# Performance work log

Measured on AMD Instinct MI355X. Metric: run time of the kernel, lower is better.

Reference implementation:

```python
"""Hybrid decoder trunk (Hymba-style parallel head groups) with two causal token mixers.

Each layer is a single mixer sub-layer with DeepNorm post-normalisation and adaLN conditioning:
    shift, scale, gate = split(SiLU(c) @ W_ada + b_ada)
    h   = x * (1 + scale) + shift                           # modulated (already normalised) stream
    P   = h @ W_in  -> [uA | vA | zA | q | k | vB | zB]     # single combined input projection
    yA  = chunked gMLP spatial gating unit (8 groups, 128-position causal chunks)
    yB  = stick-breaking attention (8 heads, strictly causal, 128-query blocks)
    y   = concat(SiLU(zA) * yA, SiLU(zB) * yB) @ W_out       # single output projection
    x   = LayerNorm(alpha * x + gate * y),  alpha = (2*DEPTH)^(1/4)
Inputs: x (BATCH, SEQ, D_MODEL) f32, c (BATCH, D_MODEL) f32, per-layer weights stacked on a DEPTH axis.
Output: (BATCH, SEQ, D_MODEL).
"""
import math
import jax, jax.numpy as jnp
from jax import lax
import numpy as np

D_MODEL = 1024
BATCH = 8
SEQ = 2048
DEPTH = 1

D_MIX = D_MODEL
D_A = D_MIX // 2
D_B = D_MIX - D_A
N_GROUPS_A = 8
GROUP_DIM_A = D_A // N_GROUPS_A
HEAD_DIM = 64
N_HEADS_B = D_B // HEAD_DIM
CHUNK = 128
Q_BLOCK = 128
D_IN_PROJ = 3 * D_A + 4 * D_B
LN_EPS = 1e-5
DEEPNORM_ALPHA = (2.0 * DEPTH) ** 0.25
DEEPNORM_BETA = (8.0 * DEPTH) ** -0.25


def layer_norm(x, g, b):
    xf = x.astype(jnp.float32)
    mu = jnp.mean(xf, axis=-1, keepdims=True)
    var = jnp.mean(jnp.square(xf - mu), axis=-1, keepdims=True)
    y = (xf - mu) * lax.rsqrt(var + LN_EPS) * g.astype(jnp.float32) + b.astype(jnp.float32)
    return y.astype(x.dtype)


def chunked_sgu(u, v, ln_g, ln_b, w_s, b_s):
    """gMLP spatial gating within causal chunks of CHUNK positions.
    u, v: (B, S, D_A) after GELU; w_s: (G, CHUNK, CHUNK); b_s: (G, CHUNK)."""
    bsz, seq, _ = u.shape
    n_chunks = seq // CHUNK
    v = layer_norm(v, ln_g, ln_b)
    v = v.reshape(bsz, n_chunks, CHUNK, N_GROUPS_A, GROUP_DIM_A)
    causal = jnp.tril(jnp.ones((CHUNK, CHUNK), dtype=bool))
    w = jnp.where(causal[None], w_s, 0.0).astype(v.dtype)
    mixed = jnp.einsum('gts,bnsgc->bntgc', w, v) + b_s.T[None, None, :, :, None]
    return u * mixed.reshape(bsz, seq, D_A)


def stick_breaking_attention(q, k, v):
    """Strictly causal stick-breaking attention.
    q, k, v: (B, H, S, Dh). A[t,s] = sigmoid(z_ts) * prod_{s<j<t} (1 - sigmoid(z_tj))."""
    bsz, n_heads, seq, dh = q.shape
    n_blocks = seq // Q_BLOCK
    scale = 1.0 / math.sqrt(dh)
    q_blocks = q.reshape(bsz, n_heads, n_blocks, Q_BLOCK, dh).transpose(2, 0, 1, 3, 4)
    s_pos = jnp.arange(seq)

    def one_block(args):
        qb, blk = args
        z = jnp.einsum('bhtd,bhsd->bhts', qb, k).astype(jnp.float32) * scale
        t_pos = blk * Q_BLOCK + jnp.arange(Q_BLOCK)
        causal = s_pos[None, :] < t_pos[:, None]
        log_beta = jax.nn.log_sigmoid(z)
        log_1m_beta = jnp.where(causal, -jax.nn.softplus(z), 0.0)
        log_stick = lax.cumsum(log_1m_beta, axis=3, reverse=True) - log_1m_beta
        a = jnp.where(causal, jnp.exp(log_beta + log_stick), 0.0).astype(v.dtype)
        return jnp.einsum('bhts,bhsd->bhtd', a, v)

    out = lax.map(one_block, (q_blocks, jnp.arange(n_blocks)))
    return out.transpose(1, 0, 3, 2, 4).reshape(bsz, seq, n_heads * dh)


def setup_inputs(seed: int = 0) -> dict:
    key = jax.random.key(seed)
    ks = jax.random.split(key, 12)
    f32 = jnp.float32
    x = jax.random.normal(ks[0], (BATCH, SEQ, D_MODEL), f32)
    c = jax.random.normal(ks[1], (BATCH, D_MODEL), f32)
    w_ada = jax.random.normal(ks[2], (DEPTH, D_MODEL, 3 * D_MODEL), f32) * (0.5 * D_MODEL ** -0.5)
    b_ada = jax.random.normal(ks[3], (DEPTH, 3 * D_MODEL), f32) * 0.02
    w_in = jax.random.normal(ks[4], (DEPTH, D_MODEL, D_IN_PROJ), f32) * D_MODEL ** -0.5
    sgu_ln_g = 1.0 + 0.05 * jax.random.normal(ks[5], (DEPTH, D_A), f32)
    sgu_ln_b = 0.02 * jax.random.normal(ks[6], (DEPTH, D_A), f32)
    w_spatial = jax.random.normal(ks[7], (DEPTH, N_GROUPS_A, CHUNK, CHUNK), f32) * CHUNK ** -0.5
    b_spatial = 1.0 + 0.1 * jax.random.normal(ks[8], (DEPTH, N_GROUPS_A, CHUNK), f32)
    w_out = jax.random.normal(ks[9], (DEPTH, D_MIX, D_MODEL), f32) * (DEEPNORM_BETA * D_MIX ** -0.5)
    ln_g = 1.0 + 0.05 * jax.random.normal(ks[10], (DEPTH, D_MODEL), f32)
    ln_b = 0.02 * jax.random.normal(ks[11], (DEPTH, D_MODEL), f32)
    return {"x": x, "c": c, "w_ada": w_ada, "b_ada": b_ada, "w_in": w_in,
            "sgu_ln_g": sgu_ln_g, "sgu_ln_b": sgu_ln_b, "w_spatial": w_spatial,
            "b_spatial": b_spatial, "w_out": w_out, "ln_g": ln_g, "ln_b": ln_b}


def reference(x, c, w_ada, b_ada, w_in, sgu_ln_g, sgu_ln_b, w_spatial, b_spatial, w_out, ln_g, ln_b):
    bsz, seq, _ = x.shape
    split_points = np.cumsum([D_A, D_A, D_A, D_B, D_B, D_B])
    silu_c = jax.nn.silu(c)
    for layer in range(DEPTH):
        mod = silu_c @ w_ada[layer] + b_ada[layer]
        shift, scale, gate = jnp.split(mod, 3, axis=-1)
        h = x * (1.0 + scale[:, None, :]) + shift[:, None, :]

        proj = h @ w_in[layer]
        u_a, v_a, z_a, q, k, v_b, z_b = jnp.split(proj, split_points, axis=-1)

        y_a = chunked_sgu(jax.nn.gelu(u_a), jax.nn.gelu(v_a), sgu_ln_g[layer], sgu_ln_b[layer],
                          w_spatial[layer], b_spatial[layer])

        def heads(t):
            return t.reshape(bsz, seq, N_HEADS_B, HEAD_DIM).transpose(0, 2, 1, 3)
        y_b = stick_breaking_attention(heads(q), heads(k), heads(v_b))

        y = jnp.concatenate([jax.nn.silu(z_a) * y_a, jax.nn.silu(z_b) * y_b], axis=-1)
        y = y @ w_out[layer]

        x = layer_norm(DEEPNORM_ALPHA * x + gate[:, None, :] * y, ln_g[layer], ln_b[layer])
    return x
```

## Files before the change

### kernel.hip

```cpp
#include <hip/hip_runtime.h>
#include <hip/hip_cooperative_groups.h>
#include <cstdint>
#include <cstdio>
namespace cg = cooperative_groups;

#ifndef MODE
#define MODE 0
#endif

typedef unsigned short bf16_t;
typedef short bf16x8 __attribute__((ext_vector_type(8)));
typedef _Float16 f16x8 __attribute__((ext_vector_type(8)));
typedef float f32x4 __attribute__((ext_vector_type(4)));
typedef float f32x16 __attribute__((ext_vector_type(16)));
typedef unsigned u32x2 __attribute__((ext_vector_type(2)));
typedef unsigned u32x4 __attribute__((ext_vector_type(4)));

constexpr int D_MODEL = 1024, BATCH = 8, SEQ = 2048, NTOK = BATCH * SEQ;
constexpr int NPROJ = 3584, CHUNK = 128, NGRP = 8, NHEAD = 8;
constexpr int C_U = 0, C_V = 512, C_ZA = 1024, C_Q = 1536, C_K = 2048, C_VB = 2560, C_ZB = 3072;
constexpr float LN_EPS = 1e-5f;
constexpr float ALPHA = 1.189207115002721f;
constexpr float LOG2E = 1.4426950408889634f;
constexpr float QSCALE = 0.125f * LOG2E;
// ... 207 lines not shown
            const f32x4 h0 = x0[u] * (1.0f + sc0) + sh0, h1 = x1[u] * (1.0f + sc1) + sh1;
            u32x4 o; o[0] = cvt_pk_bf16(h0[0], h0[1]); o[1] = cvt_pk_bf16(h0[2], h0[3]); o[2] = cvt_pk_bf16(h1[0], h1[1]); o[3] = cvt_pk_bf16(h1[2], h1[3]);
            *(u32x4*)(hb + e) = o; } }
    }
}

constexpr int BM = 256, BK = 64, HALF = 128, NXCD = 8, WGM = 8, HT = HALF * BK;
__device__ __forceinline__ int lds_byte(int r, int c) { int st = (r >> 4) * 2 + (c >> 5), rr = r & 15, cc = c & 31, ob = rr * 64 + cc * 2; return st * 1024 + (ob ^ (((ob >> 9) & 1) << 5)); }
__device__ __forceinline__ void stage_rc(int b, int& R, int& C) { int st = b / 1024, sb = b % 1024, swz = sb ^ (((sb >> 9) & 1) << 5); R = (st >> 1) * 16 + swz / 64; C = (st & 1) * 32 + (swz % 64) / 2; }

struct TileOrder {
    int nM, nN, nwg, G, c;
    __device__ void init(int M, int N, int G_, int c_) { nM = M / BM; nN = N / BM; nwg = nM * nN; G = G_; c = c_; }
    __device__ bool next(int i, int& pm, int& pn) const { const long L = (long)i * G + c; if (L >= nwg) return false; map((int)L, pm, pn); return true; }
    __device__ void map(int L, int& pm, int& pn) const {
        int wgid = L; { const int q = nwg / NXCD, r = nwg % NXCD, xcd = wgid % NXCD, off = wgid / NXCD; wgid = (xcd < r ? xcd * (q + 1) : r * (q + 1) + (xcd - r) * q) + off; }
        const int nig = WGM * nN, gid = wgid / nig, fm = gid * WGM, gsz = (nM - fm) < WGM ? (nM - fm) : WGM;
        pm = fm + ((wgid % nig) % gsz); pn = (wgid % nig) / gsz;
    }
};

struct GUnit { int pm, pn, half, hsel; };
constexpr int HTB = HALF * BK * 2;
template <class Epi, class Sched>
__device__ __forceinline__ void gemm_phase(LAS unsigned char* lds, const bf16_t* __restrict__ Ag, const bf16_t* __restrict__ Btg, const Sched& S, const Epi& E) {
    constexpr int K = D_MODEL, nt = K / BK;
    int gtx = threadIdx.x; asm volatile("" : "+v"(gtx));
    const int wid = __builtin_amdgcn_readfirstlane(gtx >> 6), lane = gtx & 63, wr = wid >> 2, wc = wid & 3, fr = lane & 15, fq = lane >> 4;
    unsigned voff[2], voffB[2];
#pragma unroll
    for (int i = 0; i < 2; ++i) { int R, C; stage_rc(gtx * 16 + i * 8192, R, C); voff[i] = (unsigned)(R * K + C) * 2u;
        const int rho = R & 31, nn = rho >> 4, ii = rho & 15, p32 = 8 * (ii >> 2) + 4 * nn + (ii & 3);
        const int Rg = Epi::PERM ? ((R >> 5) * 64 + p32) : R;
        voffB[i] = (unsigned)(Rg * K + C) * 2u; }
    constexpr size_t bstep = Epi::PERM ? (size_t)32 * K * 2 : (size_t)HALF * K * 2;
    constexpr size_t kstep = (size_t)(BK * 2), hstep = (size_t)HALF * K * 2, tstep = 2 * hstep;
    const unsigned ldsw = (unsigned)wid * 1024u;
    const int aoff = lds_byte(wr * 64 + fr, fq * 8), boff = lds_byte(wc * 32 + fr, fq * 8);
#define PG8_SA(b, h) (((b) * 2 + (h)) * HTB)
#define PG8_SB(b, h) ((4 + (b) * 2 + (h)) * HTB)
#define PG8_STAGE_(bufoff, gbase, vo) do { _Pragma("unroll") for (int _i = 0; _i < 2; ++_i) \
        __builtin_amdgcn_global_load_lds((const unsigned*)((const char*)(gbase) + (vo)[_i]), (LAS unsigned*)(lds + (bufoff) + ldsw + _i * 8192), 16, 0, 0); } while (0)
#define PG8_STAGE(bufoff, gbase) PG8_STAGE_(bufoff, gbase, voff)
#define PG8_STAGEB(bufoff, gbase, h) PG8_STAGE_(bufoff, (gbase) + (h) * bstep, voffB)
#define PG8_LDA(dst, b, h) do { _Pragma("unroll") for (int m = 0; m < 4; ++m) _Pragma("unroll") for (int k = 0; k < 2; ++k) dst[m][k] = *(const LAS bf16x8*)(lds + PG8_SA(b, h) + aoff + m * 2048 + k * 1024); } while (0)
#define PG8_LDB(dst, b, h) do { _Pragma("unroll") for (int n = 0; n < 2; ++n) _Pragma("unroll") for (int k = 0; k < 2; ++k) dst[n][k] = *(const LAS bf16x8*)(lds + PG8_SB(b, h) + boff + n * 2048 + k * 1024); } while (0)
#define PG8_MMA(ai, bj, At, Bt) do { __builtin_amdgcn_s_setprio(1); _Pragma("unroll") for (int m = 0; m < 4; ++m) _Pragma("unroll") for (int n = 0; n < 2; ++n) _Pragma("unroll") for (int k = 0; k < 2; ++k) \
        acc[ai][bj][m][n] = __builtin_amdgcn_mfma_f32_16x16x32_bf16(Bt[n][k], At[m][k], acc[ai][bj][m][n], 0, 0, 0); __builtin_amdgcn_s_setprio(0); } while (0)
#define PG8_WAIT_V(n) asm volatile("s_waitcnt vmcnt(" #n ")" ::: "memory")
#define PG8_WAIT_L(n) asm volatile("s_waitcnt lgkmcnt(" #n ")" ::: "memory")
#define PG8_BAR __builtin_amdgcn_s_barrier()
#define PG8_SCHED __builtin_amdgcn_sched_barrier(0)
    GUnit cur, nxt; int ui = 0;
    if (!S.next(0, cur)) return;
    f32x4 acc[2][2][4][2];
#pragma unroll
    for (int a = 0; a < 2; ++a)
#pragma unroll
        for (int b = 0; b < 2; ++b)
#pragma unroll
            for (int m = 0; m < 4; ++m)
#pragma unroll
                for (int n = 0; n < 2; ++n) acc[a][b][m][n] = (f32x4){0.f, 0.f, 0.f, 0.f};
    bf16x8 At[4][2], B0[2][2], B1[2][2];
    const char* cA = (const char*)Ag + (size_t)cur.pm * tstep + (size_t)cur.hsel * hstep; const char* cB = (const char*)Btg + (size_t)cur.pn * tstep;
    PG8_STAGEB(PG8_SB(0, 0), cB, 0); PG8_STAGEB(PG8_SB(0, 1), cB, 1); PG8_STAGE(PG8_SA(0, 0), cA); PG8_STAGE(PG8_SA(0, 1), cA + hstep);
    if (wr == 1) PG8_BAR;
    PG8_WAIT_V(2); PG8_BAR;
    PG8_STAGEB(PG8_SB(1, 0), cB + kstep, 0); PG8_STAGE(PG8_SA(1, 0), cA + kstep); PG8_STAGEB(PG8_SB(1, 1), cB + kstep, 1);
    PG8_WAIT_V(6); PG8_BAR;
    for (;;) {
        const bool has_next = S.next(ui + 1, nxt);
        const char* nA = has_next ? (const char*)Ag + (size_t)nxt.pm * tstep + (size_t)nxt.hsel * hstep : cA; const char* nB = has_next ? (const char*)Btg + (size_t)nxt.pn * tstep : cB;
        const bool full = !cur.half;
        for (int t = 0; t < nt; t += 2) {
            const bool last = (t == nt - 2);
            const char* a1 = cA + (size_t)(t + 1) * kstep;
            const char* a2 = last ? nA : cA + (size_t)(t + 2) * kstep; const char* b2 = last ? nB : cB + (size_t)(t + 2) * kstep;
            const char* a3 = a2 + kstep; const char* b3 = b2 + kstep;
            PG8_LDB(B0, 0, 0); PG8_LDB(B1, 0, 1); PG8_SCHED; PG8_LDA(At, 0, 0); PG8_STAGE(PG8_SA(1, 1), a1 + hstep);
            PG8_WAIT_V(8); PG8_WAIT_L(0); PG8_BAR; PG8_MMA(0, 0, At, B0); PG8_MMA(0, 1, At, B1); PG8_BAR; PG8_SCHED;
            if (full) { PG8_LDA(At, 0, 1); } PG8_STAGEB(PG8_SB(0, 0), b2, 0); PG8_STAGEB(PG8_SB(0, 1), b2, 1); PG8_STAGE(PG8_SA(0, 0), a2);
            PG8_WAIT_V(8); PG8_WAIT_L(0); PG8_BAR; if (full) { PG8_MMA(1, 0, At, B0); PG8_MMA(1, 1, At, B1); } PG8_BAR; PG8_SCHED;
            PG8_LDB(B0, 1, 0); PG8_LDB(B1, 1, 1); PG8_SCHED; PG8_LDA(At, 1, 0); PG8_STAGE(PG8_SA(0, 1), a2 + hstep);
            PG8_WAIT_V(8); PG8_WAIT_L(0); PG8_BAR; PG8_MMA(0, 0, At, B0); PG8_MMA(0, 1, At, B1); PG8_BAR; PG8_SCHED;
            if (full) { PG8_LDA(At, 1, 1); } PG8_STAGEB(PG8_SB(1, 0), b3, 0); PG8_STAGEB(PG8_SB(1, 1), b3, 1); PG8_STAGE(PG8_SA(1, 0), a3);
            PG8_WAIT_V(8); PG8_WAIT_L(0); PG8_BAR; if (full) { PG8_MMA(1, 0, At, B0); PG8_MMA(1, 1, At, B1); } PG8_BAR; PG8_SCHED;
        }
        if (wr == 0) PG8_BAR;
        E(acc, cur);
        if (!has_next) break;
#pragma unroll
        for (int a = 0; a < 2; ++a)
#pragma unroll
            for (int b = 0; b < 2; ++b)
#pragma unroll
                for (int m = 0; m < 4; ++m)
#pragma unroll
                    for (int n = 0; n < 2; ++n) acc[a][b][m][n] = (f32x4){0.f, 0.f, 0.f, 0.f};
        cur = nxt; cA = nA; cB = nB; ++ui;
        if (wr == 1) PG8_BAR;
    }
    PG8_WAIT_V(0);
    PG8_BAR;
#undef PG8_SA
#undef PG8_SB
#undef PG8_STAGE
#undef PG8_STAGEB
#undef PG8_STAGE_
#undef PG8_LDA
#undef PG8_LDB
#undef PG8_MMA
#undef PG8_WAIT_V
#undef PG8_WAIT_L
#undef PG8_BAR
#undef PG8_SCHED
}

struct InprojSched {
    TileOrder ord; int G, c, nfull, nunits;
    __device__ void init(int G_, int c_) { ord.init(NTOK, NPROJ, G_, c_); G = G_; c = c_; const int rem = ord.nwg % G, nsplit = (rem > 0 && 2 * rem <= G) ? rem : 0; nfull = ord.nwg - nsplit; nunits = nfull + 2 * nsplit; }
    __device__ bool next(int i, GUnit& u) const {
        const int L = i * G + c; if (L >= nunits) return false;
        u.half = (L >= nfull) ? 1 : 0; u.hsel = u.half ? ((L - nfull) & 1) : 0;
        ord.map(u.half ? nfull + ((L - nfull) >> 1) : L, u.pm, u.pn); return true;
    }
};
struct EpiInproj {
    static constexpr bool PERM = true;
    bf16_t* proj; float* vstb;
    __device__ __forceinline__ void operator()(const f32x4 (&acc)[2][2][4][2], const GUnit& u) const {
        int tx = threadIdx.x; asm volatile("" : "+v"(tx));
        const int wid = tx >> 6, lane = tx & 63, wr = wid >> 2, wc = wid & 3, fr = lane & 15, fq = lane >> 4;
        const int pm = u.pm, pn = u.pn, hsel = u.hsel; const bool half = u.half != 0;
        const int seg = pn >> 1;
#pragma unroll
        for (int ai = 0; ai < 2; ++ai) {
            if (half && ai == 1) break;
#pragma unroll
            for (int m = 0; m < 4; ++m) {
                const int row = pm * BM + hsel * HALF + ai * HALF + wr * 64 + m * 16 + fr;
                bf16_t* rowp = proj + (size_t)row * NPROJ + pn * BM + wc * 64 + fq * 8;
                float s1 = 0.f, s2 = 0.f;
#pragma unroll
                for (int bj = 0; bj < 2; ++bj) {
                    u32x4 o4;
#pragma unroll
                    for (int n = 0; n < 2; ++n) {
                        f32x4 v = acc[ai][bj][m][n];
                        if (seg <= 1) { const f32x2v a = gelu2_((f32x2v){v[0], v[1]}), b2 = gelu2_((f32x2v){v[2], v[3]}); v = (f32x4){a.x, a.y, b2.x, b2.y}; }
                        else if (seg == 2 || seg == 6) { const f32x2v a = silu2_((f32x2v){v[0], v[1]}), b2 = silu2_((f32x2v){v[2], v[3]}); v = (f32x4){a.x, a.y, b2.x, b2.y}; }
                        else if (seg == 3) { v = v * QSCALE; }
                        const unsigned o0 = cvt_pk_bf16(v[0], v[1]), o1 = cvt_pk_bf16(v[2], v[3]);
                        o4[2 * n] = o0; o4[2 * n + 1] = o1;
                        if (seg == 1) {
                            const float a0 = bflo(o0), a1 = bfhi(o0), a2 = bflo(o1), a3 = bfhi(o1);
                            s1 += (a0 + a1) + (a2 + a3); s2 += (a0 * a0 + a1 * a1) + (a2 * a2 + a3 * a3); }
                    }
                    *(u32x4*)(rowp + bj * 32) = o4;
                }
                if (seg == 1) {
                    s1 += __shfl_xor(s1, 16); s2 += __shfl_xor(s2, 16); s1 += __shfl_xor(s1, 32); s2 += __shfl_xor(s2, 32);
                    if (fq == 0) { float* vst = vstb + ((size_t)row * 8 + (pn & 1) * 4 + wc) * 2; vst[0] = s1; vst[1] = s2; }
                }
            }
        }
    }
};
__device__ void p_inproj(const Params& p, unsigned char* lds) {
    InprojSched S; S.init(gridDim.x, blockIdx.x);
    EpiInproj E{(bf16_t*)(p.ws + OFF_PROJ), (float*)(p.ws + OFF_VST)};
    gemm_phase<EpiInproj, InprojSched>((LAS unsigned char*)lds, (const bf16_t*)(p.ws + OFF_HB), (const bf16_t*)(p.ws + OFF_WIN), S, E);
}

constexpr size_t OFF_STATS = 256 * 1024;
struct OutprojSched { TileOrder ord;
    __device__ void init(int G_, int c_) { ord.init(NTOK, D_MODEL, G_, c_); }
    __device__ bool next(int i, GUnit& u) const { if (!ord.next(i, u.pm, u.pn)) return false; u.half = 0; u.hsel = 0; return true; } };
struct EpiOutproj {
    static constexpr bool PERM = false;
    const float* x; float* out; const float* ln_g; const float* ln_b; unsigned char* ws; unsigned char* lds; const XcdBarrier* bar; bool fused;
    __device__ __forceinline__ void operator()(f32x4 (&acc)[2][2][4][2], const GUnit& u) const {
        const float* mod = (const float*)(ws + OFF_MOD); const int pm = u.pm, pn = u.pn;
        int tx = threadIdx.x; asm volatile("" : "+v"(tx));
        const int wid = tx >> 6, lane = tx & 63, wr = wid >> 2, wc = wid & 3, fr = lane & 15, fq = lane >> 4;
        const int b = (pm * BM) / SEQ; const int col0 = pn * BM + wc * 32 + fq * 4;
        {   f32x4 gate[2][2];
#pragma unroll
            for (int bj = 0; bj < 2; ++bj)
#pragma unroll
                for (int n = 0; n < 2; ++n) gate[bj][n] = *(const f32x4*)(mod + b * 3072 + 2048 + col0 + bj * HALF + n * 16);
            f32x4 xa[4][2][2], xb[1][2][2];
#define XLOAD(dst, ai_, m_) do { const size_t off_ = (size_t)(pm * BM + (ai_) * HALF + wr * 64 + (m_) * 16 + fr) * D_MODEL + col0; \
                _Pragma("unroll") for (int bj = 0; bj < 2; ++bj) _Pragma("unroll") for (int n = 0; n < 2; ++n) dst[bj][n] = __builtin_nontemporal_load((const f32x4*)(x + off_ + bj * HALF + n * 16)); } while (0)
#define XFMA(src, ai_, m_) do { _Pragma("unroll") for (int bj = 0; bj < 2; ++bj) _Pragma("unroll") for (int n = 0; n < 2; ++n) acc[ai_][bj][m_][n] = src[bj][n] * ALPHA + gate[bj][n] * acc[ai_][bj][m_][n]; } while (0)
            XLOAD(xa[0], 0, 0); XLOAD(xa[1], 0, 1); XLOAD(xa[2], 0, 2); XLOAD(xa[3], 0, 3); XLOAD(xb[0], 1, 0);
            XFMA(xa[0], 0, 0); XFMA(xa[1], 0, 1); XFMA(xa[2], 0, 2); XFMA(xa[3], 0, 3);
            XLOAD(xa[0], 1, 1); XLOAD(xa[1], 1, 2); XLOAD(xa[2], 1, 3);
            XFMA(xb[0], 1, 0); XFMA(xa[0], 1, 1); XFMA(xa[1], 1, 2); XFMA(xa[2], 1, 3);
#undef XLOAD
#undef XFMA
        }
        if (!fused) {
#pragma unroll
            for (int ai = 0; ai < 2; ++ai)
#pragma unroll
                for (int m = 0; m < 4; ++m) { const size_t off = (size_t)(pm * BM + ai * HALF + wr * 64 + m * 16 + fr) * D_MODEL + col0;
#pragma unroll
                    for (int bj = 0; bj < 2; ++bj)
#pragma unroll
                        for (int n = 0; n < 2; ++n) *(f32x4*)(out + off + bj * HALF + n * 16) = acc[ai][bj][m][n]; }
            return;
        }
        asm volatile("s_waitcnt vmcnt(0)" ::: "memory"); __syncthreads();
        float* P = (float*)lds;
        float* S = (float*)(lds + 8192);
        float* gstats = (float*)(ws + OFF_STATS);
#pragma unroll
        for (int ai = 0; ai < 2; ++ai)
#pragma unroll
            for (int m = 0; m < 4; ++m) { float s1 = 0.f, s2 = 0.f;
#pragma unroll
                for (int bj = 0; bj < 2; ++bj)
#pragma unroll
                    for (int n = 0; n < 2; ++n) { const f32x4 v = acc[ai][bj][m][n]; s1 += (v[0] + v[1]) + (v[2] + v[3]); s2 += (v[0] * v[0] + v[1] * v[1]) + (v[2] * v[2] + v[3] * v[3]); }
                s1 += __shfl_xor(s1, 16); s2 += __shfl_xor(s2, 16); s1 += __shfl_xor(s1, 32); s2 += __shfl_xor(s2, 32);
                if (fq == 0) { const int rl = ai * HALF + wr * 64 + m * 16 + fr; P[(rl * 4 + wc) * 2] = s1; P[(rl * 4 + wc) * 2 + 1] = s2; } }
        __syncthreads();
        if (tx < 256) { const f32x4 a = *(const f32x4*)(P + tx * 8), c2 = *(const f32x4*)(P + tx * 8 + 4);
            float* gp = gstats + ((size_t)(pm * BM + tx) * 4 + pn) * 2; gp[0] = (a[0] + a[2]) + (c2[0] + c2[2]); gp[1] = (a[1] + a[3]) + (c2[1] + c2[3]); }
        xcd_barrier(*bar);
        if (tx < 256) { const float* gp = gstats + (size_t)(pm * BM + tx) * 8; const f32x4 a = *(const f32x4*)gp, c2 = *(const f32x4*)(gp + 4);
            const float mean = ((a[0] + a[2]) + (c2[0] + c2[2])) * (1.0f / 1024.f); const float ex2 = ((a[1] + a[3]) + (c2[1] + c2[3])) * (1.0f / 1024.f);
            const float var = fmaxf(ex2 - mean * mean, 0.f); S[tx * 2] = mean; S[tx * 2 + 1] = 1.0f / sqrtf(var + LN_EPS); }
        __syncthreads();
        {   f32x4 gg[2][2], bb[2][2];
#pragma unroll
            for (int bj = 0; bj < 2; ++bj)
#pragma unroll
                for (int n = 0; n < 2; ++n) { gg[bj][n] = *(const f32x4*)(ln_g + col0 + bj * HALF + n * 16); bb[bj][n] = *(const f32x4*)(ln_b + col0 + bj * HALF + n * 16); }
#pragma unroll
            for (int ai = 0; ai < 2; ++ai)
#pragma unroll
                for (int m = 0; m < 4; ++m) { const int rl = ai * HALF + wr * 64 + m * 16 + fr; const float mean = S[rl * 2], rstd = S[rl * 2 + 1];
                    const size_t off = (size_t)(pm * BM + rl) * D_MODEL + col0;
#pragma unroll
                    for (int bj = 0; bj < 2; ++bj)
#pragma unroll
                        for (int n = 0; n < 2; ++n) __builtin_nontemporal_store((acc[ai][bj][m][n] - mean) * rstd * gg[bj][n] + bb[bj][n], (f32x4*)(out + off + bj * HALF + n * 16)); } }
    }
};
__device__ void p_outproj(const Params& p, unsigned char* lds, const XcdBarrier& bar, const bool fused) {
    OutprojSched S; S.init(gridDim.x, blockIdx.x);
    EpiOutproj E{p.x, p.out, p.ln_g, p.ln_b, p.ws, lds, &bar, fused};
    gemm_phase<EpiOutproj, OutprojSched>((LAS unsigned char*)lds, (const bf16_t*)(p.ws + OFF_Y), (const bf16_t*)(p.ws + OFF_WOUT), S, E);
}

constexpr int KROW = 72;
__device__ __forceinline__ float relu_(float x) { int i = __builtin_bit_cast(int, x); i = i > 0 ? i : 0; return __builtin_bit_cast(float, i); }
__device__ __forceinline__ void softplus_pack(const f32x16& z, f16x8 (&lf)[2]) {
    unsigned w[8];
#pragma unroll
    for (int i = 0; i < 8; ++i) {
        const float z0 = z[2 * i], z1 = z[2 * i + 1];
        const float l0 = __builtin_amdgcn_logf(1.0f + __builtin_amdgcn_exp2f(-__builtin_fabsf(z0))), l1 = __builtin_amdgcn_logf(1.0f + __builtin_amdgcn_exp2f(-__builtin_fabsf(z1)));
        w[i] = cvt_pk_f16(relu_(z0) + l0, relu_(z1) + l1);
    }
    u32x4 t0 = {w[0], w[1], w[2], w[3]}, t1 = {w[4], w[5], w[6], w[7]};
    lf[0] = __builtin_bit_cast(f16x8, t0); lf[1] = __builtin_bit_cast(f16x8, t1);
}
__device__ __forceinline__ void expo_pack(const f32x16& z, const f32x16& cum, bf16x8 (&pf)[2]) {
    unsigned w[8];
#pragma unroll
    for (int i = 0; i < 8; ++i) w[i] = cvt_pk_bf16(__builtin_amdgcn_exp2f(z[2 * i] + cum[2 * i]), __builtin_amdgcn_exp2f(z[2 * i + 1] + cum[2 * i + 1]));
    u32x4 t0 = {w[0], w[1], w[2], w[3]}, t1 = {w[4], w[5], w[6], w[7]};
    pf[0] = __builtin_bit_cast(bf16x8, t0); pf[1] = __builtin_bit_cast(bf16x8, t1);
}
__device__ __forceinline__ void exp_pack(const f32x16& e, bf16x8 (&pf)[2]) {
    unsigned w[8];
#pragma unroll
    for (int i = 0; i < 8; ++i) w[i] = cvt_pk_bf16(__builtin_amdgcn_exp2f(e[2 * i]), __builtin_amdgcn_exp2f(e[2 * i + 1]));
    u32x4 t0 = {w[0], w[1], w[2], w[3]}, t1 = {w[4], w[5], w[6], w[7]};
    pf[0] = __builtin_bit_cast(bf16x8, t0); pf[1] = __builtin_bit_cast(bf16x8, t1);
}
__device__ __forceinline__ f32x16 bcast16(float v) { f32x16 r;
#pragma unroll
    for (int i = 0; i < 16; ++i) r[i] = v;
    return r; }

__device__ __forceinline__ void tile_transpose(float* reg, const f32x16& acc, const float add, const int c, const int hh, const int lane, f32x4 (&out)[4]) {
    asm volatile("" ::: "memory");
#pragma unroll
    for (int g4 = 0; g4 < 4; ++g4) { f32x4 v = {acc[4 * g4 + 0] + add, acc[4 * g4 + 1] + add, acc[4 * g4 + 2] + add, acc[4 * g4 + 3] + add}; *(f32x4*)(reg + c * 36 + 8 * g4 + 4 * hh) = v; }
    asm volatile("" ::: "memory");
    const int t = lane >> 1, half = lane & 1;
#pragma unroll
    for (int j = 0; j < 4; ++j) out[j] = *(const f32x4*)(reg + t * 36 + half * 16 + 4 * j);
    asm volatile("" ::: "memory");
}

constexpr int WAVE_LDS = 14336;
typedef short s16x4 __attribute__((ext_vector_type(4)));
constexpr int VTROW = 40;
__device__ __forceinline__ void attn_wave_item(const Params& p, unsigned char* lds, const int b, const int h, const int qblk) {
    const bf16_t* proj = (const bf16_t*)(p.ws + OFF_PROJ); bf16_t* yb = (bf16_t*)(p.ws + OFF_Y);
    int tid = threadIdx.x; asm volatile("" : "+v"(tid)); const int lane = tid & 63, wave = __builtin_amdgcn_readfirstlane(tid >> 6), c = lane & 31, hh = lane >> 5;
    bf16_t* Kw = (bf16_t*)(lds + wave * WAVE_LDS);
    LAS unsigned char* Vw = (LAS unsigned char*)lds + wave * WAVE_LDS + 4608;
    const size_t tokbase = (size_t)b * SEQ; const int tq0 = qblk * 32;
    bf16x8 qf[4];
    { const bf16_t* qp = proj + (tokbase + tq0 + c) * NPROJ + C_Q + h * 64 + hh * 8;
#pragma unroll
      for (int ks = 0; ks < 4; ++ks) qf[ks] = *(const bf16x8*)(qp + ks * 16); }
    f16x8 uf[2];
#pragma unroll
    for (int ks2 = 0; ks2 < 2; ++ks2)
#pragma unroll
        for (int jj = 0; jj < 8; ++jj) { const int key = 16 * ks2 + 8 * (jj >> 2) + 4 * hh + (jj & 3); uf[ks2][jj] = (key >= c) ? (_Float16)-1.0f : (_Float16)0.0f; }
    f32x16 o0 = bcast16(0.f), o1 = bcast16(0.f);
    float R = 0.f;
    unsigned troff[2];
    { const int blk = (lane >> 4) & 1, q = (lane & 15) >> 2, pp = lane & 3, sw = (q >> 1) & 1;
#pragma unroll
      for (int dt = 0; dt < 2; ++dt) troff[dt] = (unsigned)((4 * hh + q) * 128 + 64 * (dt ^ sw) + 16 * (2 * blk + (pp >> 1)) + 8 * (pp & 1)); }
    const int lkey = lane >> 3, lch = lane & 7;
    const bf16_t* kvbase = proj + (tokbase + lkey) * NPROJ + h * 64 + lch * 8;
    u32x4 kreg[4], vreg[4];
#pragma unroll
    for (int j = 0; j < 4; ++j) { const bf16_t* rp = kvbase + (size_t)(tq0 + 8 * j) * NPROJ; kreg[j] = *(const u32x4*)(rp + C_K); vreg[j] = *(const u32x4*)(rp + C_VB); }
#pragma unroll
    for (int ks = 0; ks < 4; ++ks) asm volatile("" : "+v"(qf[ks]));
    for (int ks0 = tq0; ks0 >= 0; ks0 -= 32) {
        asm volatile("" ::: "memory");
#pragma unroll
        for (int j = 0; j < 4; ++j) { const int key = lkey + 8 * j;
            *(u32x4*)(Kw + key * KROW + lch * 8) = kreg[j];
            *(LAS u32x4*)(Vw + key * 128 + 16 * (lch ^ (((key >> 1) & 1) << 2))) = vreg[j]; }
        asm volatile("" ::: "memory");
        if (ks0 >= 32) {
#pragma unroll
            for (int j = 0; j < 4; ++j) { const bf16_t* rp = kvbase + (size_t)(ks0 - 32 + 8 * j) * NPROJ; kreg[j] = *(const u32x4*)(rp + C_K); vreg[j] = *(const u32x4*)(rp + C_VB); }
        }
        f32x16 z = bcast16(0.f);
#pragma unroll
        for (int ks = 0; ks < 4; ++ks) { const bf16x8 kf = *(const bf16x8*)(Kw + c * KROW + ks * 16 + hh * 8); z = __builtin_amdgcn_mfma_f32_32x32x16_bf16(kf, qf[ks], z, 0, 0, 0); }
        if (ks0 == tq0) {
#pragma unroll
            for (int r = 0; r < 16; ++r) { const int sl = (r & 3) + 8 * (r >> 2) + 4 * hh; z[r] = (sl >= c) ? -__builtin_inff() : z[r]; }
        }
        f16x8 lf[2]; softplus_pack(z, lf);
        f32x16 e = z + R;
        e = __builtin_amdgcn_mfma_f32_32x32x16_f16(uf[0], lf[0], e, 0, 0, 0);
        e = __builtin_amdgcn_mfma_f32_32x32x16_f16(uf[1], lf[1], e, 0, 0, 0);
        bf16x8 pf[2]; exp_pack(e, pf);
        { const float z0 = z[0]; const float cum0 = (z0 == -__builtin_inff()) ? R : (e[0] - z0); const auto rr = __builtin_amdgcn_permlane32_swap(__float_as_uint(cum0), __float_as_uint(cum0), false, false);
          R = __uint_as_float(rr[0]); }
#pragma unroll
        for (int ks2 = 0; ks2 < 2; ++ks2) {
            const s16x4 t00 = __builtin_amdgcn_ds_read_tr16_b64_v4i16((LAS s16x4*)(Vw + troff[0] + ks2 * 2048)), t01 = __builtin_amdgcn_ds_read_tr16_b64_v4i16((LAS s16x4*)(Vw + troff[0] + ks2 * 2048 + 1024));
            const s16x4 t10 = __builtin_amdgcn_ds_read_tr16_b64_v4i16((LAS s16x4*)(Vw + troff[1] + ks2 * 2048)), t11 = __builtin_amdgcn_ds_read_tr16_b64_v4i16((LAS s16x4*)(Vw + troff[1] + ks2 * 2048 + 1024));
            const bf16x8 v0 = {t00[0], t00[1], t00[2], t00[3], t01[0], t01[1], t01[2], t01[3]}, v1 = {t10[0], t10[1], t10[2], t10[3], t11[0], t11[1], t11[2], t11[3]};
            o0 = __builtin_amdgcn_mfma_f32_32x32x16_bf16(v0, pf[ks2], o0, 0, 0, 0); o1 = __builtin_amdgcn_mfma_f32_32x32x16_bf16(v1, pf[ks2], o1, 0, 0, 0);
        }
        if (__builtin_amdgcn_ballot_w64(R > -140.0f) == 0ull) break;
    }
    { float* reg = (float*)(lds + wave * WAVE_LDS + 9728);
      const int t = lane >> 1, half = lane & 1; const size_t tok = tokbase + tq0 + t;
      const bf16_t* zp = proj + tok * NPROJ + C_ZB + h * 64 + half * 16; bf16_t* yp = yb + tok * D_MODEL + 512 + h * 64 + half * 16;
      u32x4 zz[2][2];
#pragma unroll
      for (int dt = 0; dt < 2; ++dt) { zz[dt][0] = *(const u32x4*)(zp + dt * 32); zz[dt][1] = *(const u32x4*)(zp + dt * 32 + 8); }
#pragma unroll
      for (int dt = 0; dt < 2; ++dt) { f32x4 ov[4]; tile_transpose(reg, dt ? o1 : o0, 0.f, c, hh, lane, ov);
#pragma unroll
          for (int q = 0; q < 2; ++q) { const u32x4 z4 = zz[dt][q]; const f32x4 a = ov[2 * q], b2 = ov[2 * q + 1]; u32x4 o;
              o[0] = cvt_pk_bf16(bflo(z4[0]) * a[0], bfhi(z4[0]) * a[1]); o[1] = cvt_pk_bf16(bflo(z4[1]) * a[2], bfhi(z4[1]) * a[3]);
              o[2] = cvt_pk_bf16(bflo(z4[2]) * b2[0], bfhi(z4[2]) * b2[1]); o[3] = cvt_pk_bf16(bflo(z4[3]) * b2[2], bfhi(z4[3]) * b2[3]);
              *(u32x4*)(yp + dt * 32 + 8 * q) = o; } } }
}

constexpr int VROW = 136;
__device__ __forceinline__ void sgu_item(const Params& p, unsigned char* lds, const int ch, const int hf) {
    const bf16_t* proj = (const bf16_t*)(p.ws + OFF_PROJ); bf16_t* yb = (bf16_t*)(p.ws + OFF_Y); const bf16_t* wsp = (const bf16_t*)(p.ws + OFF_WSP);
    int tid = threadIdx.x; asm volatile("" : "+v"(tid)); const int lane = tid & 63, wave = __builtin_amdgcn_readfirstlane(tid >> 6), c = lane & 31, hh = lane >> 5;
    bf16_t* vw = (bf16_t*)(lds + wave * WAVE_LDS);
    const size_t tok0 = (size_t)ch * CHUNK;
    const int g = hf * 4 + (wave >> 1), ct = wave & 1, ch0 = g * 64 + ct * 32;
    u32x4 vv[2][4]; f32x4 st[2][4];
#pragma unroll
    for (int i = 0; i < 2; ++i) { const bf16_t* vp = proj + (tok0 + lane + 64 * i) * NPROJ + C_V + ch0; const float* sp = (const float*)(p.ws + OFF_VST) + (tok0 + lane + 64 * i) * 16;
#pragma unroll
        for (int j = 0; j < 4; ++j) { vv[i][j] = *(const u32x4*)(vp + 8 * j); st[i][j] = *(const f32x4*)(sp + 4 * j); } }
    bf16x8 wf[20];
#pragma unroll
    for (int tt = 0; tt < 4; ++tt) {
#pragma unroll
        for (int ks = 0; ks < 2 * (tt + 1); ++ks) wf[tt * (tt + 1) + ks] = *(const bf16x8*)(wsp + ((size_t)(((g * 4 + tt) * 8 + ks) * 64 + lane)) * 8); }
#pragma unroll
    for (int i = 0; i < 2; ++i) { const int sidx = lane + 64 * i;
        const float s1 = ((st[i][0][0] + st[i][0][2]) + (st[i][1][0] + st[i][1][2])) + ((st[i][2][0] + st[i][2][2]) + (st[i][3][0] + st[i][3][2]));
        const float s2 = ((st[i][0][1] + st[i][0][3]) + (st[i][1][1] + st[i][1][3])) + ((st[i][2][1] + st[i][2][3]) + (st[i][3][1] + st[i][3][3]));
        const float mean = s1 * (1.0f / 512.f); const float var = fmaxf(s2 * (1.0f / 512.f) - mean * mean, 0.f); const float rstd = 1.0f / sqrtf(var + LN_EPS);
#pragma unroll
        for (int j = 0; j < 4; ++j)
#pragma unroll
            for (int e = 0; e < 4; ++e) { const int cl = 8 * j + 2 * e; const unsigned w = vv[i][j][e];
                const float a = (bflo(w) - mean) * rstd * p.sgu_g[ch0 + cl] + p.sgu_b[ch0 + cl], bb = (bfhi(w) - mean) * rstd * p.sgu_g[ch0 + cl + 1] + p.sgu_b[ch0 + cl + 1];
                vw[cl * VROW + sidx] = f2bf(a); vw[(cl + 1) * VROW + sidx] = f2bf(bb); } }
    asm volatile("" ::: "memory");
    const bf16_t* vrow = vw + c * VROW + hh * 8;
    float* reg = (float*)(lds + wave * WAVE_LDS + 9728);
#pragma unroll
    for (int tt = 0; tt < 4; ++tt) {
        const float bs = p.b_sp[g * CHUNK + tt * 32 + c];
        const int t2 = lane >> 1, half = lane & 1; const size_t tok = tok0 + tt * 32 + t2;
        const bf16_t* up = proj + tok * NPROJ + C_U + ch0 + half * 16; const bf16_t* zp = proj + tok * NPROJ + C_ZA + ch0 + half * 16; bf16_t* yp = yb + tok * D_MODEL + ch0 + half * 16;
        const u32x4 u0 = *(const u32x4*)(up), u1 = *(const u32x4*)(up + 8), z0 = *(const u32x4*)(zp), z1 = *(const u32x4*)(zp + 8);
        f32x16 acc = bcast16(0.f);
#pragma unroll
        for (int ks = 0; ks < 2 * (tt + 1); ++ks) { const bf16x8 af = *(const bf16x8*)(vrow + ks * 16); acc = __builtin_amdgcn_mfma_f32_32x32x16_bf16(af, wf[tt * (tt + 1) + ks], acc, 0, 0, 0); }
        f32x4 mv[4]; tile_transpose(reg, acc, bs, c, hh, lane, mv);
#pragma unroll
        for (int q = 0; q < 2; ++q) { const u32x4 uu = q ? u1 : u0, zz = q ? z1 : z0; const f32x4 a = mv[2 * q], b2 = mv[2 * q + 1]; u32x4 o;
            o[0] = cvt_pk_bf16(bflo(zz[0]) * bflo(uu[0]) * a[0], bfhi(zz[0]) * bfhi(uu[0]) * a[1]); o[1] = cvt_pk_bf16(bflo(zz[1]) * bflo(uu[1]) * a[2], bfhi(zz[1]) * bfhi(uu[1]) * a[3]);
            o[2] = cvt_pk_bf16(bflo(zz[2]) * bflo(uu[2]) * b2[0], bfhi(zz[2]) * bfhi(uu[2]) * b2[1]); o[3] = cvt_pk_bf16(bflo(zz[3]) * bflo(uu[3]) * b2[2], bfhi(zz[3]) * bfhi(uu[3]) * b2[3]);
            *(u32x4*)(yp + 8 * q) = o; }
    }
    asm volatile("" ::: "memory");
}

__device__ void p_mixers(const Params& p, unsigned char* lds) {
    const int wave = __builtin_amdgcn_readfirstlane((int)threadIdx.x >> 6);
    const int sgu_step = (wave < 4) ? 0 : 2;
    for (int it = blockIdx.x; it < 256; it += gridDim.x) {
        const int xcd = it & 7, slot = it >> 3; const int bh = xcd * 8 + (slot >> 2), pr = slot & 3;
        int u = 0;
        for (int step = 0; step < 3; ++step) {
            if (step == sgu_step) sgu_item(p, lds, it >> 1, it & 1);
            else { attn_wave_item(p, lds, bh >> 3, bh & 7, (u ? pr : 7 - pr) * 8 + wave); ++u; }
        }
    }
}

__device__ void p_ln(const Params& p) {
    int tid = threadIdx.x; asm volatile("" : "+v"(tid)); const int lane = tid & 63, wave = tid >> 6;
    for (int row = blockIdx.x * 8 + wave; row < NTOK; row += gridDim.x * 8) {
        float* rp = p.out + (size_t)row * D_MODEL; f32x4 v[4]; float s = 0.f;
#pragma unroll
        for (int j = 0; j < 4; ++j) { v[j] = *(const f32x4*)(rp + lane * 4 + 256 * j); s += (v[j][0] + v[j][1]) + (v[j][2] + v[j][3]); }
#pragma unroll
        for (int o = 32; o; o >>= 1) s += __shfl_xor(s, o);
        const float mu = s * (1.0f / 1024.f); float q = 0.f;
#pragma unroll
        for (int j = 0; j < 4; ++j) { const f32x4 d = v[j] - mu; q += (d[0] * d[0] + d[1] * d[1]) + (d[2] * d[2] + d[3] * d[3]); }
#pragma unroll
        for (int o = 32; o; o >>= 1) q += __shfl_xor(q, o);
        const float rstd = 1.0f / sqrtf(q * (1.0f / 1024.f) + LN_EPS);
#pragma unroll
        for (int j = 0; j < 4; ++j) { const int col = lane * 4 + 256 * j; const f32x4 g = *(const f32x4*)(p.ln_g + col), bb = *(const f32x4*)(p.ln_b + col);
            *(f32x4*)(rp + col) = (v[j] - mu) * rstd * g + bb; }
    }
}

#if MODE == 0
__global__ void __launch_bounds__(NT, 2) mega(Params p) {
    extern __shared__ __attribute__((aligned(16))) unsigned char lds[];
    volatile LAS unsigned* st = (volatile LAS unsigned*)((LAS unsigned char*)lds + 131072);
    if (threadIdx.x == 0) { st[0] = 0u; st[1] = 0u; st[2] = 0u; st[3] = 0u; }
    __syncthreads();
    const XcdBarrier bar = xcd_barrier_post(g_bar, st);
    if (p.pad == 0x7fffffff) cg::this_grid().sync();
    p0_prologue(p, lds); xcd_barrier(bar);
    p_hconv(p); xcd_barrier(bar);
    p_inproj(p, lds); xcd_barrier(bar);
    p_mixers(p, lds); xcd_barrier(bar);
    const bool fused = (gridDim.x == 256);
    p_outproj(p, lds, bar, fused);
    if (!fused) { xcd_barrier(bar); p_ln(p); }
    xcd_barrier_retire(g_bar);
}
#else
__global__ void __launch_bounds__(NT, 2) mega(Params p) { extern __shared__ __attribute__((aligned(16))) unsigned char lds[]; p0_prologue(p, lds); }
__global__ void __launch_bounds__(NT, 2) k_ph1(Params p) { p_hconv(p); }
__global__ void __launch_bounds__(NT, 2) k_ph2(Params p) { extern __shared__ __attribute__((aligned(16))) unsigned char lds[]; p_inproj(p, lds); }
__global__ void __launch_bounds__(NT, 2) k_ph3(Params p) { extern __shared__ __attribute__((aligned(16))) unsigned char lds[]; p_mixers(p, lds); }
__global__ void __launch_bounds__(NT, 2) k_ph4(Params p) { extern __shared__ __attribute__((aligned(16))) unsigned char lds[]; XcdBarrier bar{}; p_outproj(p, lds, bar, false); }
__global__ void __launch_bounds__(NT, 2) k_ph5(Params p) { p_ln(p); }
#endif

extern "C" void kernel_launch(void* const* d_in, const int* in_sizes, int n_in, void* d_out, int out_size, void* d_ws, size_t ws_size, hipStream_t stream) {
    static int grid_blocks = 0;
    if (!grid_blocks) {
        int dev = 0, cus = 0, per_cu = 0;
        (void)hipGetDevice(&dev);
        (void)hipDeviceGetAttribute(&cus, hipDeviceAttributeMultiprocessorCount, dev);
        if (hipFuncSetAttribute((const void*)mega, hipFuncAttributeMaxDynamicSharedMemorySize, LDS_BYTES) != hipSuccess) fprintf(stderr, "hipFuncSetAttribute failed\n");
        if (hipOccupancyMaxActiveBlocksPerMultiprocessor(&per_cu, (const void*)mega, NT, LDS_BYTES) != hipSuccess || per_cu < 1) { fprintf(stderr, "occupancy query: %d\n", per_cu); per_cu = 1; }
        (void)hipGetLastError();
        if (per_cu > 1) per_cu = 1;
        grid_blocks = cus * per_cu;
    }
    Params p{};
    p.x = (const float*)d_in[0]; p.c = (const float*)d_in[1]; p.w_ada = (const float*)d_in[2]; p.b_ada = (const float*)d_in[3]; p.w_in = (const float*)d_in[4];
    p.sgu_g = (const float*)d_in[5]; p.sgu_b = (const float*)d_in[6]; p.w_sp = (const float*)d_in[7]; p.b_sp = (const float*)d_in[8]; p.w_out = (const float*)d_in[9];
    p.ln_g = (const float*)d_in[10]; p.ln_b = (const float*)d_in[11]; p.out = (float*)d_out; p.ws = (unsigned char*)d_ws; p.phase = 0; p.pad = 0;
#if MODE == 0
    void* args[] = {&p};
    hipError_t e = hipLaunchCooperativeKernel((const void*)mega, dim3(grid_blocks), dim3(NT), args, LDS_BYTES, stream);
    if (e != hipSuccess) fprintf(stderr, "cooperative launch failed: %s (grid %d)\n", hipGetErrorString(e), grid_blocks);
#else
    hipFuncSetAttribute((const void*)k_ph2, hipFuncAttributeMaxDynamicSharedMemorySize, LDS_BYTES);
    hipFuncSetAttribute((const void*)k_ph3, hipFuncAttributeMaxDynamicSharedMemorySize, LDS_BYTES);
    hipFuncSetAttribute((const void*)k_ph4, hipFuncAttributeMaxDynamicSharedMemorySize, LDS_BYTES);
    hipLaunchKernelGGL(mega, dim3(grid_blocks), dim3(NT), LDS_BYTES, stream, p);
    hipLaunchKernelGGL(k_ph1, dim3(grid_blocks), dim3(NT), 0, stream, p);
    hipLaunchKernelGGL(k_ph2, dim3(grid_blocks), dim3(NT), LDS_BYTES, stream, p);
    hipLaunchKernelGGL(k_ph3, dim3(grid_blocks), dim3(NT), LDS_BYTES, stream, p);
    hipLaunchKernelGGL(k_ph4, dim3(grid_blocks), dim3(NT), LDS_BYTES, stream, p);
    hipLaunchKernelGGL(k_ph5, dim3(grid_blocks), dim3(NT), 0, stream, p);
#endif
}
```

Measured before the change: 290.3 us.

## Process two 32-query tiles per attention wave item to share K/V loads

Each attention wave item now handles 64 queries, two 32-row Q tiles, instead of 32, so each K/V block loaded into LDS and each V transpose read is reused by both tiles. The loop starts one block later so the upper tile can do its diagonal block first, and each tile has its own mask and early-exit flag. The mixer schedule is simplified to one SGU call plus one attention item per wave, with query-block assignment changed to wave*4+pr. This adds register pressure from doubled Q fragments and accumulators, and may unbalance work across waves.

```diff
diff --git a/kernel.hip b/kernel.hip
--- a/kernel.hip
+++ b/kernel.hip
@@ -533,23 +533,23 @@
 constexpr int WAVE_LDS = 14336;
 typedef short s16x4 __attribute__((ext_vector_type(4)));
 constexpr int VTROW = 40;
-__device__ __forceinline__ void attn_wave_item(const Params& p, unsigned char* lds, const int b, const int h, const int qblk) {
+__device__ __forceinline__ void attn_wave_item(const Params& p, unsigned char* lds, const int b, const int h, const int qb64) {
     const bf16_t* proj = (const bf16_t*)(p.ws + OFF_PROJ); bf16_t* yb = (bf16_t*)(p.ws + OFF_Y);
     int tid = threadIdx.x; asm volatile("" : "+v"(tid)); const int lane = tid & 63, wave = __builtin_amdgcn_readfirstlane(tid >> 6), c = lane & 31, hh = lane >> 5;
     bf16_t* Kw = (bf16_t*)(lds + wave * WAVE_LDS);
     LAS unsigned char* Vw = (LAS unsigned char*)lds + wave * WAVE_LDS + 4608;
-    const size_t tokbase = (size_t)b * SEQ; const int tq0 = qblk * 32;
-    bf16x8 qf[4];
+    const size_t tokbase = (size_t)b * SEQ; const int tq0 = qb64 * 64;
+    bf16x8 qfA[4], qfB[4];
     { const bf16_t* qp = proj + (tokbase + tq0 + c) * NPROJ + C_Q + h * 64 + hh * 8;
 #pragma unroll
-      for (int ks = 0; ks < 4; ++ks) qf[ks] = *(const bf16x8*)(qp + ks * 16); }
+      for (int ks = 0; ks < 4; ++ks) { qfA[ks] = *(const bf16x8*)(qp + ks * 16); qfB[ks] = *(const bf16x8*)(qp + (size_t)32 * NPROJ + ks * 16); } }
     f16x8 uf[2];
 #pragma unroll
     for (int ks2 = 0; ks2 < 2; ++ks2)
 #pragma unroll
         for (int jj = 0; jj < 8; ++jj) { const int key = 16 * ks2 + 8 * (jj >> 2) + 4 * hh + (jj & 3); uf[ks2][jj] = (key >= c) ? (_Float16)-1.0f : (_Float16)0.0f; }
-    f32x16 o0 = bcast16(0.f), o1 = bcast16(0.f);
-    float R = 0.f;
+    f32x16 oA0 = bcast16(0.f), oA1 = bcast16(0.f), oB0 = bcast16(0.f), oB1 = bcast16(0.f);
+    float RA = 0.f, RB = 0.f;
     unsigned troff[2];
     { const int blk = (lane >> 4) & 1, q = (lane & 15) >> 2, pp = lane & 3, sw = (q >> 1) & 1;
 #pragma unroll
@@ -558,10 +558,20 @@
     const bf16_t* kvbase = proj + (tokbase + lkey) * NPROJ + h * 64 + lch * 8;
     u32x4 kreg[4], vreg[4];
 #pragma unroll
-    for (int j = 0; j < 4; ++j) { const bf16_t* rp = kvbase + (size_t)(tq0 + 8 * j) * NPROJ; kreg[j] = *(const u32x4*)(rp + C_K); vreg[j] = *(const u32x4*)(rp + C_VB); }
-#pragma unroll
-    for (int ks = 0; ks < 4; ++ks) asm volatile("" : "+v"(qf[ks]));
-    for (int ks0 = tq0; ks0 >= 0; ks0 -= 32) {
+    for (int j = 0; j < 4; ++j) { const bf16_t* rp = kvbase + (size_t)(tq0 + 32 + 8 * j) * NPROJ; kreg[j] = *(const u32x4*)(rp + C_K); vreg[j] = *(const u32x4*)(rp + C_VB); }
+#pragma unroll
+    for (int ks = 0; ks < 4; ++ks) { asm volatile("" : "+v"(qfA[ks])); asm volatile("" : "+v"(qfB[ks])); }
+    bool doneA = false, doneB = false;
+#define ATT_QK(Z, QF) do { Z = bcast16(0.f); _Pragma("unroll") for (int ks = 0; ks < 4; ++ks) { const bf16x8 kf = *(const bf16x8*)(Kw + c * KROW + ks * 16 + hh * 8); Z = __builtin_amdgcn_mfma_f32_32x32x16_bf16(kf, QF[ks], Z, 0, 0, 0); } } while (0)
+#define ATT_MASK(Z) do { _Pragma("unroll") for (int r = 0; r < 16; ++r) { const int sl = (r & 3) + 8 * (r >> 2) + 4 * hh; Z[r] = (sl >= c) ? -__builtin_inff() : Z[r]; } } while (0)
+#define ATT_BACK(Z, RR, O0, O1, V0A, V1A, V0B, V1B) do { f16x8 lf[2]; softplus_pack(Z, lf); f32x16 e = Z + RR; \
+        e = __builtin_amdgcn_mfma_f32_32x32x16_f16(uf[0], lf[0], e, 0, 0, 0); e = __builtin_amdgcn_mfma_f32_32x32x16_f16(uf[1], lf[1], e, 0, 0, 0); \
+        bf16x8 pf[2]; exp_pack(e, pf); \
+        { const float z0 = Z[0]; const float cum0 = (z0 == -__builtin_inff()) ? RR : (e[0] - z0); \
+          const auto rr = __builtin_amdgcn_permlane32_swap(__float_as_uint(cum0), __float_as_uint(cum0), false, false); RR = __uint_as_float(rr[0]); } \
+        O0 = __builtin_amdgcn_mfma_f32_32x32x16_bf16(V0A, pf[0], O0, 0, 0, 0); O1 = __builtin_amdgcn_mfma_f32_32x32x16_bf16(V1A, pf[0], O1, 0, 0, 0); \
+        O0 = __builtin_amdgcn_mfma_f32_32x32x16_bf16(V0B, pf[1], O0, 0, 0, 0); O1 = __builtin_amdgcn_mfma_f32_32x32x16_bf16(V1B, pf[1], O1, 0, 0, 0); } while (0)
+    for (int ks0 = tq0 + 32; ks0 >= 0; ks0 -= 32) {
         asm volatile("" ::: "memory");
 #pragma unroll
         for (int j = 0; j < 4; ++j) { const int key = lkey + 8 * j;
@@ -572,37 +582,38 @@
 #pragma unroll
             for (int j = 0; j < 4; ++j) { const bf16_t* rp = kvbase + (size_t)(ks0 - 32 + 8 * j) * NPROJ; kreg[j] = *(const u32x4*)(rp + C_K); vreg[j] = *(const u32x4*)(rp + C_VB); }
         }
-        f32x16 z = bcast16(0.f);
-#pragma unroll
-        for (int ks = 0; ks < 4; ++ks) { const bf16x8 kf = *(const bf16x8*)(Kw + c * KROW + ks * 16 + hh * 8); z = __builtin_amdgcn_mfma_f32_32x32x16_bf16(kf, qf[ks], z, 0, 0, 0); }
-        if (ks0 == tq0) {
-#pragma unroll
-            for (int r = 0; r < 16; ++r) { const int sl = (r & 3) + 8 * (r >> 2) + 4 * hh; z[r] = (sl >= c) ? -__builtin_inff() : z[r]; }
-        }
-        f16x8 lf[2]; softplus_pack(z, lf);
-        f32x16 e = z + R;
-        e = __builtin_amdgcn_mfma_f32_32x32x16_f16(uf[0], lf[0], e, 0, 0, 0);
-        e = __builtin_amdgcn_mfma_f32_32x32x16_f16(uf[1], lf[1], e, 0, 0, 0);
-        bf16x8 pf[2]; exp_pack(e, pf);
-        { const float z0 = z[0]; const float cum0 = (z0 == -__builtin_inff()) ? R : (e[0] - z0); const auto rr = __builtin_amdgcn_permlane32_swap(__float_as_uint(cum0), __float_as_uint(cum0), false, false);
-          R = __uint_as_float(rr[0]); }
-#pragma unroll
-        for (int ks2 = 0; ks2 < 2; ++ks2) {
-            const s16x4 t00 = __builtin_amdgcn_ds_read_tr16_b64_v4i16((LAS s16x4*)(Vw + troff[0] + ks2 * 2048)), t01 = __builtin_amdgcn_ds_read_tr16_b64_v4i16((LAS s16x4*)(Vw + troff[0] + ks2 * 2048 + 1024));
-            const s16x4 t10 = __builtin_amdgcn_ds_read_tr16_b64_v4i16((LAS s16x4*)(Vw + troff[1] + ks2 * 2048)), t11 = __builtin_amdgcn_ds_read_tr16_b64_v4i16((LAS s16x4*)(Vw + troff[1] + ks2 * 2048 + 1024));
-            const bf16x8 v0 = {t00[0], t00[1], t00[2], t00[3], t01[0], t01[1], t01[2], t01[3]}, v1 = {t10[0], t10[1], t10[2], t10[3], t11[0], t11[1], t11[2], t11[3]};
-            o0 = __builtin_amdgcn_mfma_f32_32x32x16_bf16(v0, pf[ks2], o0, 0, 0, 0); o1 = __builtin_amdgcn_mfma_f32_32x32x16_bf16(v1, pf[ks2], o1, 0, 0, 0);
-        }
-        if (__builtin_amdgcn_ballot_w64(R > -140.0f) == 0ull) break;
-    }
-    { float* reg = (float*)(lds + wave * WAVE_LDS + 9728);
-      const int t = lane >> 1, half = lane & 1; const size_t tok = tokbase + tq0 + t;
+        bf16x8 v00, v10, v01, v11;
+        { const s16x4 a0 = __builtin_amdgcn_ds_read_tr16_b64_v4i16((LAS s16x4*)(Vw + troff[0])), a1 = __builtin_amdgcn_ds_read_tr16_b64_v4i16((LAS s16x4*)(Vw + troff[0] + 1024));
+          const s16x4 b0 = __builtin_amdgcn_ds_read_tr16_b64_v4i16((LAS s16x4*)(Vw + troff[1])), b1 = __builtin_amdgcn_ds_read_tr16_b64_v4i16((LAS s16x4*)(Vw + troff[1] + 1024));
+          const s16x4 c0 = __builtin_amdgcn_ds_read_tr16_b64_v4i16((LAS s16x4*)(Vw + troff[0] + 2048)), c1 = __builtin_amdgcn_ds_read_tr16_b64_v4i16((LAS s16x4*)(Vw + troff[0] + 3072));
+          const s16x4 d0 = __builtin_amdgcn_ds_read_tr16_b64_v4i16((LAS s16x4*)(Vw + troff[1] + 2048)), d1 = __builtin_amdgcn_ds_read_tr16_b64_v4i16((LAS s16x4*)(Vw + troff[1] + 3072));
+          v00 = (bf16x8){a0[0], a0[1], a0[2], a0[3], a1[0], a1[1], a1[2], a1[3]}; v10 = (bf16x8){b0[0], b0[1], b0[2], b0[3], b1[0], b1[1], b1[2], b1[3]};
+          v01 = (bf16x8){c0[0], c0[1], c0[2], c0[3], c1[0], c1[1], c1[2], c1[3]}; v11 = (bf16x8){d0[0], d0[1], d0[2], d0[3], d1[0], d1[1], d1[2], d1[3]}; }
+        if (ks0 < tq0 && !doneA && !doneB) {
+            f32x16 zA, zB; ATT_QK(zA, qfA); ATT_QK(zB, qfB);
+            ATT_BACK(zB, RB, oB0, oB1, v00, v10, v01, v11);
+            ATT_BACK(zA, RA, oA0, oA1, v00, v10, v01, v11);
+        } else {
+            if (!doneB) { f32x16 zB; ATT_QK(zB, qfB); if (ks0 == tq0 + 32) ATT_MASK(zB); ATT_BACK(zB, RB, oB0, oB1, v00, v10, v01, v11); }
+            if (!doneA && ks0 <= tq0) { f32x16 zA; ATT_QK(zA, qfA); if (ks0 == tq0) ATT_MASK(zA); ATT_BACK(zA, RA, oA0, oA1, v00, v10, v01, v11); }
+        }
+        doneB = doneB || (__builtin_amdgcn_ballot_w64(RB > -140.0f) == 0ull);
+        doneA = doneA || (ks0 <= tq0 && __builtin_amdgcn_ballot_w64(RA > -140.0f) == 0ull);
+        if (doneA && doneB) break;
+    }
+#undef ATT_QK
+#undef ATT_MASK
+#undef ATT_BACK
+    float* reg = (float*)(lds + wave * WAVE_LDS + 9728);
+#pragma unroll
+    for (int g = 0; g < 2; ++g) {
+      const int t = lane >> 1, half = lane & 1; const size_t tok = tokbase + tq0 + 32 * g + t;
       const bf16_t* zp = proj + tok * NPROJ + C_ZB + h * 64 + half * 16; bf16_t* yp = yb + tok * D_MODEL + 512 + h * 64 + half * 16;
       u32x4 zz[2][2];
 #pragma unroll
       for (int dt = 0; dt < 2; ++dt) { zz[dt][0] = *(const u32x4*)(zp + dt * 32); zz[dt][1] = *(const u32x4*)(zp + dt * 32 + 8); }
 #pragma unroll
-      for (int dt = 0; dt < 2; ++dt) { f32x4 ov[4]; tile_transpose(reg, dt ? o1 : o0, 0.f, c, hh, lane, ov);
+      for (int dt = 0; dt < 2; ++dt) { f32x4 ov[4]; tile_transpose(reg, g ? (dt ? oB1 : oB0) : (dt ? oA1 : oA0), 0.f, c, hh, lane, ov);
 #pragma unroll
           for (int q = 0; q < 2; ++q) { const u32x4 z4 = zz[dt][q]; const f32x4 a = ov[2 * q], b2 = ov[2 * q + 1]; u32x4 o;
               o[0] = cvt_pk_bf16(bflo(z4[0]) * a[0], bfhi(z4[0]) * a[1]); o[1] = cvt_pk_bf16(bflo(z4[1]) * a[2], bfhi(z4[1]) * a[3]);
@@ -662,14 +673,11 @@
 
 __device__ void p_mixers(const Params& p, unsigned char* lds) {
     const int wave = __builtin_amdgcn_readfirstlane((int)threadIdx.x >> 6);
-    const int sgu_step = (wave < 4) ? 0 : 2;
     for (int it = blockIdx.x; it < 256; it += gridDim.x) {
         const int xcd = it & 7, slot = it >> 3; const int bh = xcd * 8 + (slot >> 2), pr = slot & 3;
-        int u = 0;
-        for (int step = 0; step < 3; ++step) {
-            if (step == sgu_step) sgu_item(p, lds, it >> 1, it & 1);
-            else { attn_wave_item(p, lds, bh >> 3, bh & 7, (u ? pr : 7 - pr) * 8 + wave); ++u; }
-        }
+        if (wave < 4) sgu_item(p, lds, it >> 1, it & 1);
+        attn_wave_item(p, lds, bh >> 3, bh & 7, wave * 4 + pr);
+        if (wave >= 4) sgu_item(p, lds, it >> 1, it & 1);
     }
 }
 
```

New measurement: 289.2 us. Within noise of the previous version (-0.4%).
